# Kernel tuning notes

Hardware: AMD Instinct MI355X
Metric: run time of the kernel (lower is better)

## Reference

```python
"""One inference step (DEPTH layers) of a hybrid streaming encoder trunk.

Each layer (sandwich RMSNorm around every sub-layer):
  h = x + 0.5 * post1(SwiGLU_1(pre1(x)))                 macaron half-step FFN
  n = pre_mix(h); [z_a | x_b] = n @ w_in                  one combined input projection
  a = gMLP spatial gating over 128-position chunks       (4 head groups x 128 ch)
  b = S5 diagonal complex SSM + half-GLU                  (32 groups x 16 ch, P=64)
  h = h + post_mix(concat(norm(a), norm(b)) @ w_out)      one output projection
  y = h + 0.5 * post2(SwiGLU_2(pre2(h)))                 macaron half-step FFN

Inputs:
  x_prompt (BATCH, SEQ, D_MODEL): first SEQ frames of BATCH new streams.
  x_sample (DEC_BATCH, DEC_SEQ, D_MODEL): next frames of DEC_BATCH running streams
     (positions PAST_LEN..PAST_LEN+DEC_SEQ-1; PAST_LEN is a multiple of 128).
  state_ssm_re, state_ssm_im (DEPTH, DEC_BATCH, B_GROUPS, B_STATE): carried S5 state.
  followed by the per-layer weights (leading DEPTH axis).

Returns the tuple
  (y_prompt (BATCH, SEQ, D_MODEL),
   y_sample (DEC_BATCH, DEC_SEQ, D_MODEL),
   state_ssm_re_prompt (DEPTH, BATCH, B_GROUPS, B_STATE),
   state_ssm_im_prompt (DEPTH, BATCH, B_GROUPS, B_STATE),
   state_ssm_re_sample (DEPTH, DEC_BATCH, B_GROUPS, B_STATE),
   state_ssm_im_sample (DEPTH, DEC_BATCH, B_GROUPS, B_STATE),
   state_gmlp_v_sample (DEPTH, DEC_BATCH, DEC_SEQ, A_WIDTH))
The prompt leaves no gMLP rows (SEQ ends on a 128-chunk boundary); the sample
frames open a new 128-chunk, so their normalised v rows are the new gMLP state.
"""
import math
import jax, jax.numpy as jnp
from jax import lax

D_MODEL = 1024
BATCH = 2
SEQ = 16384
DEPTH = 1
DEC_BATCH = 8
DEC_SEQ = 16

CHUNK = 64
D_FF = 2816
A_WIDTH = 512
A_HEADS = 4
A_HEAD_DIM = A_WIDTH // A_HEADS
A_CHUNK = 128
B_WIDTH = 512
B_GROUP = 16
B_GROUPS = B_WIDTH // B_GROUP
B_STATE = 64
D_MIX = A_WIDTH + B_WIDTH
D_IN = 2 * A_WIDTH + B_WIDTH
EPS = 1e-6
DT_MIN = 1e-3
DT_MAX = 1e-1


def _rmsnorm(x, g):
    xf = x.astype(jnp.float32)
    y = xf * lax.rsqrt(jnp.mean(xf * xf, axis=-1, keepdims=True) + EPS)
    return (y * g.astype(jnp.float32)).astype(x.dtype)


def _swiglu(x, w_gate, w_up, w_down):
    return (jax.nn.silu(x @ w_gate) * (x @ w_up)) @ w_down


def _gmlp_mixer(z, g_v, w_s, b_s):
    bsz, length, _ = z.shape
    z = jax.nn.gelu(z)
    u, v = jnp.split(z, 2, axis=-1)
    v = _rmsnorm(v.reshape(bsz, length, A_HEADS, A_HEAD_DIM), g_v.reshape(A_HEADS, A_HEAD_DIM))
    c = min(length, A_CHUNK)
    mask = jnp.tril(jnp.ones((c, c), dtype=bool))
    ws = jnp.where(mask, w_s[:, :c, :c], 0)
    vc = v.reshape(bsz, length // c, c, A_HEADS, A_HEAD_DIM)
    s = jnp.einsum('hts,bnshd->bnthd', ws, vc) + b_s[:, :c].T[None, None, :, :, None]
    out = u * s.reshape(bsz, length, A_WIDTH)
    return out, v.reshape(bsz, length, A_WIDTH)


def _s5_mixer(xb, s0, lam_re, lam_im, log_dt, b_re, b_im, c_re, c_im, d_skip, w_glu, b_glu):
    bsz, length, _ = xb.shape
    f32 = jnp.float32
    lam = lax.complex(lam_re.astype(f32), lam_im.astype(f32))
    dt = jnp.exp(log_dt.astype(f32))[:, None]
    lam_bar = jnp.exp(lam * dt)
    b_bar = ((lam_bar - 1.0) / lam)[:, :, None] * lax.complex(b_re.astype(f32), b_im.astype(f32))
    c_mat = lax.complex(c_re.astype(f32), c_im.astype(f32))
    u = xb.astype(f32).reshape(bsz, length, B_GROUPS, B_GROUP)
    bu = jnp.einsum('gpn,blgn->blgp', b_bar, u.astype(jnp.complex64))
    bu = bu.at[:, 0].add(lam_bar[None] * s0)
    a = jnp.broadcast_to(lam_bar, bu.shape)

    def combine(left, right):
        a_l, b_l = left
        a_r, b_r = right
        return a_l * a_r, a_r * b_l + b_r

    _, states = lax.associative_scan(combine, (a, bu), axis=1)
    y = jnp.einsum('gnp,blgp->blgn', c_mat, states).real + d_skip.astype(f32).reshape(B_GROUPS, B_GROUP) * u
    y = jax.nn.gelu(y.reshape(bsz, length, B_WIDTH))
    y = y * jax.nn.sigmoid(y @ w_glu.astype(f32) + b_glu.astype(f32))
    return y.astype(xb.dtype), states[:, -1]


def _layer(x, s0, g_ffn1_pre, w_ffn1_gate, w_ffn1_up, w_ffn1_down, g_ffn1_post,
           g_mix_pre, w_in, gmlp_g_v, gmlp_w_s, gmlp_b_s,
           s5_lam_re, s5_lam_im, s5_log_dt, s5_b_re, s5_b_im, s5_c_re, s5_c_im, s5_d,
           s5_w_glu, s5_b_glu, g_a_out, g_b_out, w_out, g_mix_post,
           g_ffn2_pre, w_ffn2_gate, w_ffn2_up, w_ffn2_down, g_ffn2_post):
    h = x + 0.5 * _rmsnorm(_swiglu(_rmsnorm(x, g_ffn1_pre), w_ffn1_gate, w_ffn1_up, w_ffn1_down), g_ffn1_post)
    proj = _rmsnorm(h, g_mix_pre) @ w_in
    a_out, v_rows = _gmlp_mixer(proj[..., :2 * A_WIDTH], gmlp_g_v, gmlp_w_s, gmlp_b_s)
    b_out, s_last = _s5_mixer(proj[..., 2 * A_WIDTH:], s0, s5_lam_re, s5_lam_im, s5_log_dt,
                              s5_b_re, s5_b_im, s5_c_re, s5_c_im, s5_d, s5_w_glu, s5_b_glu)
    mixed = jnp.concatenate([_rmsnorm(a_out, g_a_out), _rmsnorm(b_out, g_b_out)], axis=-1) @ w_out
    h = h + _rmsnorm(mixed, g_mix_post)
    h = h + 0.5 * _rmsnorm(_swiglu(_rmsnorm(h, g_ffn2_pre), w_ffn2_gate, w_ffn2_up, w_ffn2_down), g_ffn2_post)
    return h, v_rows, s_last


def setup_inputs(seed: int = 0) -> dict:
    key = jax.random.key(seed)
    ks = iter(jax.random.split(key, 64))
    f32 = jnp.float32

    def nrm(shape, scale):
        return scale * jax.random.normal(next(ks), shape, f32)

    def gain(n):
        return 1.0 + nrm((DEPTH, n), 0.02)

    L = DEPTH
    inp = {}
    inp['x_prompt'] = nrm((BATCH, SEQ, D_MODEL), 1.0)
    inp['x_sample'] = nrm((DEC_BATCH, DEC_SEQ, D_MODEL), 1.0)
    inp['state_ssm_re'] = nrm((L, DEC_BATCH, B_GROUPS, B_STATE), 0.1)
    inp['state_ssm_im'] = nrm((L, DEC_BATCH, B_GROUPS, B_STATE), 0.1)
    inp['g_ffn1_pre'] = gain(D_MODEL)
    inp['w_ffn1_gate'] = nrm((L, D_MODEL, D_FF), D_MODEL ** -0.5)
    inp['w_ffn1_up'] = nrm((L, D_MODEL, D_FF), D_MODEL ** -0.5)
    inp['w_ffn1_down'] = nrm((L, D_FF, D_MODEL), D_FF ** -0.5)
    inp['g_ffn1_post'] = gain(D_MODEL)
    inp['g_mix_pre'] = gain(D_MODEL)
    inp['w_in'] = nrm((L, D_MODEL, D_IN), D_MODEL ** -0.5)
    inp['gmlp_g_v'] = gain(A_WIDTH)
    inp['gmlp_w_s'] = nrm((L, A_HEADS, A_CHUNK, A_CHUNK), A_CHUNK ** -0.5)
    inp['gmlp_b_s'] = 1.0 + nrm((L, A_HEADS, A_CHUNK), 0.02)
    inp['s5_lam_re'] = -0.5 + nrm((L, B_GROUPS, B_STATE), 0.01)
    inp['s5_lam_im'] = jnp.pi * jnp.arange(B_STATE, dtype=f32) + nrm((L, B_GROUPS, B_STATE), 0.01)
    inp['s5_log_dt'] = jax.random.uniform(next(ks), (L, B_GROUPS), f32, math.log(DT_MIN), math.log(DT_MAX))
    inp['s5_b_re'] = nrm((L, B_GROUPS, B_STATE, B_GROUP), (2.0 * B_GROUP) ** -0.5)
    inp['s5_b_im'] = nrm((L, B_GROUPS, B_STATE, B_GROUP), (2.0 * B_GROUP) ** -0.5)
    inp['s5_c_re'] = nrm((L, B_GROUPS, B_GROUP, B_STATE), (2.0 * B_STATE) ** -0.5)
    inp['s5_c_im'] = nrm((L, B_GROUPS, B_GROUP, B_STATE), (2.0 * B_STATE) ** -0.5)
    inp['s5_d'] = nrm((L, B_WIDTH), 1.0)
    inp['s5_w_glu'] = nrm((L, B_WIDTH, B_WIDTH), B_WIDTH ** -0.5)
    inp['s5_b_glu'] = nrm((L, B_WIDTH), 0.02)
    inp['g_a_out'] = gain(A_WIDTH)
    inp['g_b_out'] = gain(B_WIDTH)
    inp['w_out'] = nrm((L, D_MIX, D_MODEL), D_MIX ** -0.5)
    inp['g_mix_post'] = gain(D_MODEL)
    inp['g_ffn2_pre'] = gain(D_MODEL)
    inp['w_ffn2_gate'] = nrm((L, D_MODEL, D_FF), D_MODEL ** -0.5)
    inp['w_ffn2_up'] = nrm((L, D_MODEL, D_FF), D_MODEL ** -0.5)
    inp['w_ffn2_down'] = nrm((L, D_FF, D_MODEL), D_FF ** -0.5)
    inp['g_ffn2_post'] = gain(D_MODEL)
    return inp


def reference(x_prompt, x_sample, state_ssm_re, state_ssm_im,
              g_ffn1_pre, w_ffn1_gate, w_ffn1_up, w_ffn1_down, g_ffn1_post,
              g_mix_pre, w_in, gmlp_g_v, gmlp_w_s, gmlp_b_s,
              s5_lam_re, s5_lam_im, s5_log_dt, s5_b_re, s5_b_im, s5_c_re, s5_c_im, s5_d,
              s5_w_glu, s5_b_glu, g_a_out, g_b_out, w_out, g_mix_post,
              g_ffn2_pre, w_ffn2_gate, w_ffn2_up, w_ffn2_down, g_ffn2_post):
    if x_sample.shape[1] > CHUNK:
        raise ValueError('a later-chunk request holds at most CHUNK frames')
    weights = (g_ffn1_pre, w_ffn1_gate, w_ffn1_up, w_ffn1_down, g_ffn1_post,
               g_mix_pre, w_in, gmlp_g_v, gmlp_w_s, gmlp_b_s,
               s5_lam_re, s5_lam_im, s5_log_dt, s5_b_re, s5_b_im, s5_c_re, s5_c_im, s5_d,
               s5_w_glu, s5_b_glu, g_a_out, g_b_out, w_out, g_mix_post,
               g_ffn2_pre, w_ffn2_gate, w_ffn2_up, w_ffn2_down, g_ffn2_post)
    y_p, y_s = x_prompt, x_sample
    fin_p_list, fin_s_list, v_s_list = [], [], []
    for l in range(DEPTH):
        lw = [w[l] for w in weights]
        s0_p = jnp.zeros((x_prompt.shape[0], B_GROUPS, B_STATE), jnp.complex64)
        s0_s = lax.complex(state_ssm_re[l].astype(jnp.float32), state_ssm_im[l].astype(jnp.float32))
        y_p, _, fin_p = _layer(y_p, s0_p, *lw)
        y_s, v_s, fin_s = _layer(y_s, s0_s, *lw)
        fin_p_list.append(fin_p)
        fin_s_list.append(fin_s)
        v_s_list.append(v_s)
    fin_p = jnp.stack(fin_p_list)
    fin_s = jnp.stack(fin_s_list)
    sdt = state_ssm_re.dtype
    state_ssm_re_prompt = fin_p.real.astype(sdt)
    state_ssm_im_prompt = fin_p.imag.astype(sdt)
    state_ssm_re_sample = fin_s.real.astype(sdt)
    state_ssm_im_sample = fin_s.imag.astype(sdt)
    state_gmlp_v_sample = jnp.stack(v_s_list)
    return (y_p, y_s, state_ssm_re_prompt, state_ssm_im_prompt, state_ssm_re_sample, state_ssm_im_sample, state_gmlp_v_sample)
```

## Files before the change

kernel.hip:

```cpp
#include <hip/hip_runtime.h>
#include <hip/hip_cooperative_groups.h>
#include <cstdio>
#include <cstdint>
namespace cg = cooperative_groups;
__device__ __forceinline__ int fresh_tid() { int t = (int)threadIdx.x; asm volatile("" : "+v"(t)); return t; }
namespace pg8 {
#define PG8_LAS __attribute__((address_space(3)))
typedef unsigned short bf16_t;
typedef short bf16x8 __attribute__((ext_vector_type(8)));
typedef float f32x4 __attribute__((ext_vector_type(4)));
typedef unsigned u32x4 __attribute__((ext_vector_type(4)));
constexpr int BM = 256, BK = 64, HALF = 128, HTB = HALF * BK * 2  , STAGE_BYTES = 8 * HTB, NXCD = 8, WGM = 8;

__host__ __device__ __forceinline__ int lds_byte(int r, int c) { const int st = (r >> 4) * 2 + (c >> 5), rr = r & 15, cc = c & 31, ob = rr * 64 + cc * 2; return st * 1024 + (ob ^ (((ob >> 9) & 1) << 5)); }
__host__ __device__ __forceinline__ void stage_rc(int b, int& R, int& C) { const int st = b / 1024, sb = b % 1024, swz = sb ^ (((sb >> 9) & 1) << 5); R = (st >> 1) * 16 + swz / 64; C = (st & 1) * 32 + (swz % 64) / 2; }
__host__ __device__ __forceinline__ int perm32(int rho) { const int n = rho >> 4, i = rho & 15; return 8 * (i >> 2) + 4 * n + (i & 3); }

struct Unit { int pm, pn; };
struct Gemm { const bf16_t* A; const bf16_t* Bt; int M, N, K; };

struct StaticOrder {
    int nM, nN, nwg, G, c;
    __host__ __device__ void init(int M, int N, int G_, int c_) { nM = M / BM; nN = N / BM; nwg = nM * nN; G = G_; c = c_; }
    __host__ __device__ bool next(int i, Unit& u) const {
// ... 52 lines not shown
#pragma unroll
                        for (int j = 0; j < 4; ++j) { v0[j] = gelu_t(v0[j]); v1[j] = gelu_t(v1[j]); } } }
                    if (MODE == 2) {
                        const u32x4 y = *(const u32x4*)(Y + row * ldy + col);
                        v0 = v0 + b0; v1 = v1 + b1;
                        v0[0] = bf_lo(y.x) * sigmoid_f(v0[0]); v0[1] = bf_hi(y.x) * sigmoid_f(v0[1]); v0[2] = bf_lo(y.y) * sigmoid_f(v0[2]); v0[3] = bf_hi(y.y) * sigmoid_f(v0[3]);
                        v1[0] = bf_lo(y.z) * sigmoid_f(v1[0]); v1[1] = bf_hi(y.z) * sigmoid_f(v1[1]); v1[2] = bf_lo(y.w) * sigmoid_f(v1[2]); v1[3] = bf_hi(y.w) * sigmoid_f(v1[3]);
                    }
                    u32x4 w; w.x = cvt_pk_bf16(v0[0], v0[1]); w.y = cvt_pk_bf16(v0[2], v0[3]); w.z = cvt_pk_bf16(v1[0], v1[1]); w.w = cvt_pk_bf16(v1[2], v1[3]);
                    *(u32x4*)(O + row * ldc + col) = w;
                }
        }
    }
};

template <class Epi, class Sched, bool ALIGN_EPI = false, bool SP2 = false>
__device__ __forceinline__ void gemm_phase(PG8_LAS unsigned char* lds, const Gemm g, const Sched& S, const Epi& E) {
    const int tid = fresh_tid(), wid = __builtin_amdgcn_readfirstlane(tid >> 6), lane = tid & 63, wr = wid >> 2, wc = wid & 3, fr = lane & 15, fq = lane >> 4;
    const int K = g.K, nt = K / BK;
    unsigned voffA[2], voffB[2];
#pragma unroll
    for (int i = 0; i < 2; ++i) { int R, C; stage_rc(tid * 16 + i * 8192, R, C); const int Rb = Epi::PERM ? ((R & ~31) + perm32(R & 31)) : R;
        voffA[i] = (unsigned)(R * K + C) * 2u; voffB[i] = (unsigned)(Rb * K + C) * 2u; }
    const size_t kstep = (size_t)(BK * 2);
    const size_t hstep = (size_t)HALF * K * 2;
    const size_t tstep = 2 * hstep;
    const unsigned ldsw = (unsigned)wid * 1024u;
    const int aoff = lds_byte(wr * 64 + fr, fq * 8), boff = lds_byte(wc * 32 + fr, fq * 8);
#define PG8_SA(b, h) (((b) * 2 + (h)) * HTB)
#define PG8_SB(b, h) ((4 + (b) * 2 + (h)) * HTB)
// ... 97 lines not shown
#undef PG8_MMA
#undef PG8_WAIT_V
#undef PG8_WAIT_L
#undef PG8_BAR
#undef PG8_SCHED
}
}

constexpr int DM = 1024, SEQ = 16384, NBATCH = 2, MPROMPT = NBATCH * SEQ, DEC_B = 8, DEC_S = 16;
constexpr int M = MPROMPT + DEC_B * DEC_S;
constexpr int MPAD = 33024;
constexpr int DFF = 2816, DIN = 1536, AW = 512, BWD = 512, NG = 32, NP = 64, GN = 16;
constexpr int NTILE = M / 128;
constexpr float EPS = 1e-6f;
constexpr int NWAVES = 8, NTHREADS = 512;

constexpr size_t MiB = 1u << 20;
constexpr size_t WS_WGU1 = 1 * MiB, WS_WD1 = 12 * MiB, WS_WIN = 18 * MiB, WS_WGLU = 21 * MiB, WS_WOUT = 22 * MiB, WS_WGU2 = 24 * MiB, WS_WD2 = 35 * MiB;
constexpr size_t WS_WEFF = 41 * MiB, WS_BB = 42 * MiB, WS_CM = 42 * MiB + 131072, WS_LAM = 42 * MiB + 262144, WS_E = 43 * MiB;
constexpr size_t WS_XN = 48 * MiB, WS_D = 113 * MiB, WS_H = 178 * MiB, WS_Z = 178 * MiB, WS_YB = 275 * MiB, WS_MIX = 356 * MiB, WS_CR = 421 * MiB, WS_END = 426 * MiB;
static_assert(WS_XN + (size_t)MPAD * DM * 2 <= WS_D && WS_D + (size_t)MPAD * DM * 2 <= WS_H && WS_H + (size_t)MPAD * DFF * 2 <= WS_MIX, "ws map");
static_assert(WS_Z + (size_t)MPAD * DIN * 2 <= WS_YB && WS_YB + (size_t)MPAD * BWD * 2 <= WS_H + (size_t)MPAD * DFF * 2 && WS_MIX + (size_t)MPAD * DM * 2 <= WS_CR && WS_CR + (size_t)NTILE * NG * NP * 8 <= WS_END, "ws map 2");
static_assert(WS_E + (size_t)NTILE * NG * NP * 8 <= WS_XN, "ws map 3");

constexpr size_t OFF_Y = 0, OFF_SRE_P = (size_t)M * DM, OFF_SIM_P = OFF_SRE_P + NBATCH * NG * NP, OFF_SRE_S = OFF_SIM_P + NBATCH * NG * NP,
                 OFF_SIM_S = OFF_SRE_S + DEC_B * NG * NP, OFF_V_S = OFF_SIM_S + DEC_B * NG * NP;

constexpr int GEMM_LDS = 131072;
constexpr int S5_ROW = 132;
constexpr int S5_WAVE_BYTES = 32 * S5_ROW * 4;
constexpr int VT_STRIDE = 136;
constexpr int LDS_BYTES = 147456;
static_assert(NWAVES * (S5_WAVE_BYTES + 1024) <= LDS_BYTES - 64 && 128 * VT_STRIDE * 2 + 4096 <= LDS_BYTES - 64, "lds map");

// ... 9 lines not shown

using pg8::cvt_pk_bf16; using pg8::bf_lo; using pg8::bf_hi; using pg8::gelu_t;

__device__ __forceinline__ float wave_sum(float v) {
#pragma unroll
    for (int o = 1; o < 64; o <<= 1) v += __shfl_xor(v, o);
    return v;
}
__device__ __forceinline__ unsigned cvt_pk_nv(float lo, float hi) { unsigned r; asm("v_cvt_pk_bf16_f32 %0, %1, %2" : "=v"(r) : "v"(lo), "v"(hi)); return r; }
__device__ __forceinline__ bf16 f2bf(float f) { return (bf16)(cvt_pk_nv(f, 0.f) & 0xffffu); }


__device__ __forceinline__ double dexp(double x) {
    const double y = x * (1.0 / 256.0); double t = 1.0;
#pragma unroll
    for (int i = 12; i >= 1; --i) t = 1.0 + t * y / (double)i;
#pragma unroll
    for (int i = 0; i < 8; ++i) t = t * t;
    return t;
}
__device__ __forceinline__ void dsincos(double x, double& s, double& c) {
    const double twopi = 6.283185307179586476925286766559;
    const double k = rint(x / twopi); const double r = x - k * twopi, r2 = r * r;
    double ts = r, tc = 1.0; s = r; c = 1.0;
#pragma unroll
    for (int i = 1; i <= 15; ++i) { tc = -tc * r2 / (double)((2 * i - 1) * (2 * i)); ts = -ts * r2 / (double)((2 * i) * (2 * i + 1)); c += tc; s += ts; }
}

typedef const float* cfp_t;
typedef __attribute__((address_space(4))) cfp_t const* kin_t;
__device__ __forceinline__ const float* karg_in(int i) {
    auto k = __builtin_amdgcn_kernarg_segment_ptr();
    asm volatile("" : "+s"(k));
    return ((kin_t)k)[i];
}
struct Ctx {
    __device__ __forceinline__ const float* in(int i) const { return karg_in(i); }
    __device__ __forceinline__ float* out() const { return (float*)karg_in(33); }
    __device__ __forceinline__ unsigned char* ws() const { return (unsigned char*)karg_in(34); }
#define WSP(name, T, off) __device__ __forceinline__ T* name() const { return (T*)(ws() + (off)); }
    WSP(Wgu1, bf16, WS_WGU1) WSP(Wd1, bf16, WS_WD1) WSP(Win, bf16, WS_WIN) WSP(Wglu, bf16, WS_WGLU) WSP(Wout, bf16, WS_WOUT) WSP(Wgu2, bf16, WS_WGU2) WSP(Wd2, bf16, WS_WD2)
    WSP(Weff, bf16, WS_WEFF) WSP(BB, bf16, WS_BB) WSP(CM, bf16, WS_CM) WSP(XN, bf16, WS_XN) WSP(D, bf16, WS_D) WSP(H, bf16, WS_H) WSP(Z, bf16, WS_Z) WSP(YB, bf16, WS_YB) WSP(MIX, bf16, WS_MIX)
    WSP(LAM, float, WS_LAM) WSP(E, float, WS_E)
#undef WSP
};

__device__ __forceinline__ void p0_transpose_item(const float* W, int N, bf16* WT, int K, int k0, int n0, int drow0, LAS float* scr, int lane) {
#pragma unroll 8
    for (int i = 0; i < 32; ++i) { const int kk = 2 * i + (lane >> 5); scr[kk * 33 + (lane & 31)] = W[(size_t)(k0 + kk) * N + n0 + (lane & 31)]; }
    LDS_FENCE();
    const int c = lane & 7;
#pragma unroll
    for (int j = 0; j < 4; ++j) { const int n = (lane >> 3) + 8 * j; const LAS float* s = scr + (8 * c) * 33 + n;
        v4u o; o.x = cvt_pk_bf16(s[0 * 33], s[1 * 33]); o.y = cvt_pk_bf16(s[2 * 33], s[3 * 33]); o.z = cvt_pk_bf16(s[4 * 33], s[5 * 33]); o.w = cvt_pk_bf16(s[6 * 33], s[7 * 33]);
        *(v4u*)(WT + (size_t)(drow0 + n) * K + k0 + 8 * c) = o; }
    LDS_FENCE();
}
__device__ __forceinline__ void p0_matrix_item(const float* W, int K, int N, bf16* WT, int mode, int item, LAS float* scr, int lane) {
    const int nblk = N / 32, kb = item / nblk, nb = item % nblk, n0 = 32 * nb;
    const int drow0 = (mode == 0) ? n0 : (256 * (n0 / 128) + (n0 % 128) + (mode == 2 ? 128 : 0));
    p0_transpose_item(W, N, WT, K, 64 * kb, n0, drow0, scr, lane);
}
__device__ __forceinline__ const float* xrow_ptr(const Ctx& C, int row) { return row < MPROMPT ? C.in(0) + (size_t)row * DM : C.in(1) + (size_t)(row - MPROMPT) * DM; }

__device__ __forceinline__ void row_xn(const float* xrow, const float* g, bf16* orow, int lane) {
    v4f v[4]; float s = 0.f;
#pragma unroll
    for (int j = 0; j < 4; ++j) { v[j] = *(const v4f*)(xrow + 4 * lane + 256 * j); s += (v[j].x * v[j].x + v[j].y * v[j].y) + (v[j].z * v[j].z + v[j].w * v[j].w); }
    const float r = rsqrtf(wave_sum(s) * (1.f / DM) + EPS);
#pragma unroll
    for (int j = 0; j < 4; ++j) { const v4f gg = *(const v4f*)(g + 4 * lane + 256 * j); const v4f o = v[j] * r * gg;
        v2u w; w.x = cvt_pk_bf16(o.x, o.y); w.y = cvt_pk_bf16(o.z, o.w); *(v2u*)(orow + 4 * lane + 256 * j) = w; }
}
__device__ __forceinline__ void row_res(const float* base, const bf16* drow, const float* gpost, float scale, float* out, const float* gnext, bf16* xn, int lane) {
    v4f d[4]; float s = 0.f;
#pragma unroll
    for (int j = 0; j < 4; ++j) { const v2u w = *(const v2u*)(drow + 4 * lane + 256 * j); d[j] = (v4f){bf_lo(w.x), bf_hi(w.x), bf_lo(w.y), bf_hi(w.y)};
        s += (d[j].x * d[j].x + d[j].y * d[j].y) + (d[j].z * d[j].z + d[j].w * d[j].w); }
    const float r1 = rsqrtf(wave_sum(s) * (1.f / DM) + EPS) * scale; float s2 = 0.f;
#pragma unroll
    for (int j = 0; j < 4; ++j) { const v4f b = *(const v4f*)(base + 4 * lane + 256 * j); const v4f gp = *(const v4f*)(gpost + 4 * lane + 256 * j);
        d[j] = b + d[j] * r1 * gp; s2 += (d[j].x * d[j].x + d[j].y * d[j].y) + (d[j].z * d[j].z + d[j].w * d[j].w);
        *(v4f*)(out + 4 * lane + 256 * j) = d[j]; }
    if (xn) {
        const float r2 = rsqrtf(wave_sum(s2) * (1.f / DM) + EPS);
#pragma unroll
        for (int j = 0; j < 4; ++j) { const v4f gg = *(const v4f*)(gnext + 4 * lane + 256 * j); const v4f o = d[j] * r2 * gg;
            v2u w; w.x = cvt_pk_bf16(o.x, o.y); w.y = cvt_pk_bf16(o.z, o.w); *(v2u*)(xn + 4 * lane + 256 * j) = w; }
    }
}
__device__ __forceinline__ void row_norm512(bf16* row, const float* g, int lane) {
    const v4u w = *(const v4u*)(row + 8 * lane);
    float v[8] = {bf_lo(w.x), bf_hi(w.x), bf_lo(w.y), bf_hi(w.y), bf_lo(w.z), bf_hi(w.z), bf_lo(w.w), bf_hi(w.w)};
    float s = 0.f;
#pragma unroll
    for (int i = 0; i < 8; ++i) s += v[i] * v[i];
    const float r = rsqrtf(wave_sum(s) * (1.f / 512.f) + EPS);
    const v4f g0 = *(const v4f*)(g + 8 * lane), g1 = *(const v4f*)(g + 8 * lane + 4);
    v4u o; o.x = cvt_pk_bf16(v[0] * r * g0.x, v[1] * r * g0.y); o.y = cvt_pk_bf16(v[2] * r * g0.z, v[3] * r * g0.w);
    o.z = cvt_pk_bf16(v[4] * r * g1.x, v[5] * r * g1.y); o.w = cvt_pk_bf16(v[6] * r * g1.z, v[7] * r * g1.w);
    *(v4u*)(row + 8 * lane) = o;
}

__device__ __forceinline__ void p0_prologue(const Ctx& C, LAS unsigned char* lds, int wave, int lane, int tid) {
    LAS float* scr = (LAS float*)(lds + wave * 16384);
    const int gw = blockIdx.x * NWAVES + wave, NGW = gridDim.x * NWAVES;
    constexpr int I_GU = (DM / 64) * (DFF / 32), I_D = (DFF / 64) * (DM / 32), I_IN = (DM / 64) * (DIN / 32), I_GLU = (BWD / 64) * (BWD / 32), I_OUT = (DM / 64) * (DM / 32);
    constexpr int NITEMS = 4 * I_GU + 2 * I_D + I_IN + I_GLU + I_OUT;
    for (int it = gw; it < NITEMS; it += NGW) {
        int r = it;
        if (r < I_GU) { p0_matrix_item(C.in(5), DM, DFF, C.Wgu1(), 1, r, scr, lane); continue; } r -= I_GU;
        if (r < I_GU) { p0_matrix_item(C.in(6), DM, DFF, C.Wgu1(), 2, r, scr, lane); continue; } r -= I_GU;
        if (r < I_GU) { p0_matrix_item(C.in(29), DM, DFF, C.Wgu2(), 1, r, scr, lane); continue; } r -= I_GU;
        if (r < I_GU) { p0_matrix_item(C.in(30), DM, DFF, C.Wgu2(), 2, r, scr, lane); continue; } r -= I_GU;
        if (r < I_D) { p0_matrix_item(C.in(7), DFF, DM, C.Wd1(), 0, r, scr, lane); continue; } r -= I_D;
        if (r < I_D) { p0_matrix_item(C.in(31), DFF, DM, C.Wd2(), 0, r, scr, lane); continue; } r -= I_D;
        if (r < I_IN) { p0_matrix_item(C.in(10), DM, DIN, C.Win(), 0, r, scr, lane); continue; } r -= I_IN;
        if (r < I_GLU) { p0_matrix_item(C.in(22), BWD, BWD, C.Wglu(), 0, r, scr, lane); continue; } r -= I_GLU;
        p0_matrix_item(C.in(26), DM, DM, C.Wout(), 0, r, scr, lane);
    }
    for (int m = gw; m < M; m += NGW) row_xn(xrow_ptr(C, m), C.in(4), C.XN() + (size_t)m * DM, lane);
    const int gt = blockIdx.x * NTHREADS + tid, NGT = gridDim.x * NTHREADS;
    for (int idx = gt; idx < NG * NP; idx += NGT) {
        const int g = idx / NP, p = idx % NP;
        const double lr = (double)C.in(14)[idx], li = (double)C.in(15)[idx], dt = dexp((double)C.in(16)[g]);
        double s1, c1, s8, c8; dsincos(li * dt, s1, c1); dsincos(li * dt * 128.0, s8, c8);
        const double er = dexp(lr * dt), lbr = er * c1, lbi = er * s1;
        const double e8 = dexp(lr * dt * 128.0), l8r = e8 * c8, l8i = e8 * s8;
        C.LAM()[0 * 2048 + idx] = (float)lbr; C.LAM()[1 * 2048 + idx] = (float)lbi; C.LAM()[2 * 2048 + idx] = (float)l8r; C.LAM()[3 * 2048 + idx] = (float)l8i;
        const double a = lbr - 1.0, b = lbi, den = lr * lr + li * li, cr = (a * lr + b * li) / den, ci = (b * lr - a * li) / den;
        for (int n = 0; n < GN; ++n) {
            const double br = (double)C.in(17)[(size_t)idx * GN + n], bi = (double)C.in(18)[(size_t)idx * GN + n];
            C.BB()[((size_t)g * 128 + 2 * p) * GN + n] = f2bf((float)(cr * br - ci * bi));
            C.BB()[((size_t)g * 128 + 2 * p + 1) * GN + n] = f2bf((float)(cr * bi + ci * br));
            C.CM()[((size_t)g * GN + n) * 128 + 2 * p] = f2bf(C.in(19)[((size_t)g * GN + n) * NP + p]);
            C.CM()[((size_t)g * GN + n) * 128 + 2 * p + 1] = f2bf(-C.in(20)[((size_t)g * GN + n) * NP + p]);
        }
    }
// ... 281 lines not shown
            if (og + 1u == (tg + 1u) * nx) xb_add(&bar[XB_TOPGEN], 1u);
            else XB_SPIN(xb_ld(&bar[XB_TOPGEN]) == tg, bar);
            __builtin_amdgcn_fence(__ATOMIC_ACQUIRE, "agent");
            xb_add(&bar[XB_XGEN(b.x)], 1u);
            asm volatile("s_waitcnt vmcnt(0)" ::: "memory");
        } else {
            XB_SPIN(xb_ld(&bar[XB_XGEN(b.x)]) == gen, bar);
            __builtin_amdgcn_fence(__ATOMIC_ACQUIRE, "agent");
            asm volatile("s_waitcnt vmcnt(0)" ::: "memory");
        }
    }
    __syncthreads();
}

template <int MODE>
__device__ __forceinline__ void small_gemm(LAS unsigned char* lds, const bf16* A, const bf16* Bt, int N, int K, bf16* O, int ldc, int act_cols, const float* bias, const bf16* Yv, int ldy) {
    FTID; const int wave = WAVE, lane = LANE, tl = lane & 31, hh = lane >> 5;
    LAS float* red = (LAS float*)lds;
    const int nct = N / 32, nitems = 4 * nct, kw = K / 8, nks = kw / 16;
    for (int item = BX; item < nitems; item += GSZ) {
        const int rt = item & 3, ct = item >> 2;
        const int hc = 32 * ct + tl;
        const int brow = (MODE == 3) ? (256 * (hc >> 7) + (hc & 127)) : hc;
        const bf16* ap = A + (size_t)(32 * rt + tl) * K + wave * kw + 8 * hh;
        const bf16* bp = Bt + (size_t)brow * K + wave * kw + 8 * hh;
        v16f acc0, acc1;
#pragma unroll
        for (int r = 0; r < 16; ++r) { acc0[r] = 0.f; acc1[r] = 0.f; }
#pragma unroll 4
        for (int ks = 0; ks < nks; ++ks) {
            const bfx8 a = *(const bfx8*)(ap + 16 * ks);
// ... 34 lines not shown
#endif

__global__ void __launch_bounds__(NTHREADS, 2) fwd_kernel(Args args) {
    extern __shared__ __attribute__((aligned(16))) unsigned char lds_raw[];
    cg::grid_group grid = cg::this_grid();
    LAS unsigned char* lds = (LAS unsigned char*)lds_raw;
    Ctx C;
    if (threadIdx.x < 16) ((volatile LAS unsigned*)(lds + MISC_OFF))[threadIdx.x] = 0u;
    __syncthreads();
    (void)xcd_barrier_post((unsigned*)(C.ws() + WS_CTL), (volatile LAS unsigned*)(lds + MISC_OFF));
#define XBAR() do { XcdBarrier b_; b_.bar = (unsigned*)(C.ws() + WS_CTL); b_.x = xb_xcc_id(); b_.st = (volatile LAS unsigned*)(lds + MISC_OFF); xcd_barrier(b_); } while (0)
    { FTID; p0_prologue(C, lds, WAVE, LANE, TID); }
    grid.sync();
    { pg8::Gemm g{C.XN(), C.Wgu1(), MPROMPT, 2 * DFF, DM}; pg8::StaticOrder S; S.init(MPROMPT, 2 * DFF, GSZ, BX); pg8::EpiSwiglu E{C.H(), DFF};
      pg8::gemm_phase<pg8::EpiSwiglu, pg8::StaticOrder, true, true>(lds, g, S, E); }
    small_gemm<3>(lds, C.XN() + (size_t)MPROMPT * DM, C.Wgu1(), DFF, DM, C.H() + (size_t)MPROMPT * DFF, DFF, 0, nullptr, nullptr, 0);
    XBAR();
    { pg8::Gemm g{C.H(), C.Wd1(), MPROMPT, DM, DFF}; pg8::StaticOrder S; S.init(MPROMPT, DM, GSZ, BX); pg8::EpiBf16<0> E{C.D(), DM, 0, nullptr, nullptr, 0};
      pg8::gemm_phase<pg8::EpiBf16<0>, pg8::StaticOrder, true, true>(lds, g, S, E); }
    small_gemm<0>(lds, C.H() + (size_t)MPROMPT * DFF, C.Wd1(), DM, DFF, C.D() + (size_t)MPROMPT * DM, DM, 0, nullptr, nullptr, 0);
    XBAR();
    { FTID; for (int m = GWV; m < M; m += NGWV) row_res(xrow_ptr(C, m), C.D() + (size_t)m * DM, C.in(8), 0.5f, C.out() + (size_t)m * DM, C.in(9), C.XN() + (size_t)m * DM, LANE); }
    XBAR();
    { pg8::Gemm g{C.XN(), C.Win(), MPROMPT, DIN, DM}; pg8::StaticOrder S; S.init(MPROMPT, DIN, GSZ, BX); pg8::EpiBf16<1> E{C.Z(), DIN, 2 * AW, nullptr, nullptr, 0};
      pg8::gemm_phase<pg8::EpiBf16<1>, pg8::StaticOrder, true, true>(lds, g, S, E); }
    small_gemm<1>(lds, C.XN() + (size_t)MPROMPT * DM, C.Win(), DIN, DM, C.Z() + (size_t)MPROMPT * DIN, DIN, 2 * AW, nullptr, nullptr, 0);
    XBAR();
    { FTID; for (int T = BX; T < NTILE - 1; T += GSZ) {
        s5_tile<false>(C, T, 0, 4, lds, WAVE, LANE);
        __syncthreads();
        gmlp_tile(C, T, lds, WAVE, LANE, TID);
    } }
    XBAR();
    { FTID; for (int T = BX; T < NTILE - 1; T += GSZ) s5_tile<true>(C, T, 0, 4, lds, WAVE, LANE);
      if (BX >= 1 && BX <= 4) s5_tile<true>(C, NTILE - 1, BX - 1, BX, lds, WAVE, LANE);
      if (BX == 0) { __syncthreads(); gmlp_tile(C, NTILE - 1, lds, WAVE, LANE, TID); } }
    XBAR();
    { pg8::Gemm g{C.YB(), C.Wglu(), MPROMPT, BWD, BWD}; pg8::StaticOrder S; S.init(MPROMPT, BWD, GSZ, BX); pg8::EpiBf16<2> E{C.MIX() + AW, DM, 0, C.in(23), C.YB(), BWD};
      pg8::gemm_phase<pg8::EpiBf16<2>, pg8::StaticOrder, true, true>(lds, g, S, E); }
    small_gemm<2>(lds, C.YB() + (size_t)MPROMPT * BWD, C.Wglu(), BWD, BWD, C.MIX() + (size_t)MPROMPT * DM + AW, DM, 0, C.in(23), C.YB() + (size_t)MPROMPT * BWD, BWD);
    XBAR();
    { FTID; for (int m = GWV; m < M; m += NGWV) row_norm512(C.MIX() + (size_t)m * DM + AW, C.in(25), LANE); }
    XBAR();
    { pg8::Gemm g{C.MIX(), C.Wout(), MPROMPT, DM, DM}; pg8::StaticOrder S; S.init(MPROMPT, DM, GSZ, BX); pg8::EpiBf16<0> E{C.D(), DM, 0, nullptr, nullptr, 0};
      pg8::gemm_phase<pg8::EpiBf16<0>, pg8::StaticOrder, true, true>(lds, g, S, E); }
    small_gemm<0>(lds, C.MIX() + (size_t)MPROMPT * DM, C.Wout(), DM, DM, C.D() + (size_t)MPROMPT * DM, DM, 0, nullptr, nullptr, 0);
    XBAR();
    { FTID; for (int m = GWV; m < M; m += NGWV) row_res(C.out() + (size_t)m * DM, C.D() + (size_t)m * DM, C.in(27), 1.0f, C.out() + (size_t)m * DM, C.in(28), C.XN() + (size_t)m * DM, LANE); }
    XBAR();
    { pg8::Gemm g{C.XN(), C.Wgu2(), MPROMPT, 2 * DFF, DM}; pg8::StaticOrder S; S.init(MPROMPT, 2 * DFF, GSZ, BX); pg8::EpiSwiglu E{C.H(), DFF};
      pg8::gemm_phase<pg8::EpiSwiglu, pg8::StaticOrder, true, true>(lds, g, S, E); }
    small_gemm<3>(lds, C.XN() + (size_t)MPROMPT * DM, C.Wgu2(), DFF, DM, C.H() + (size_t)MPROMPT * DFF, DFF, 0, nullptr, nullptr, 0);
    XBAR();
    { pg8::Gemm g{C.H(), C.Wd2(), MPROMPT, DM, DFF}; pg8::StaticOrder S; S.init(MPROMPT, DM, GSZ, BX); pg8::EpiBf16<0> E{C.D(), DM, 0, nullptr, nullptr, 0};
      pg8::gemm_phase<pg8::EpiBf16<0>, pg8::StaticOrder, true, true>(lds, g, S, E); }
    small_gemm<0>(lds, C.H() + (size_t)MPROMPT * DFF, C.Wd2(), DM, DFF, C.D() + (size_t)MPROMPT * DM, DM, 0, nullptr, nullptr, 0);
    XBAR();
    { FTID; for (int m = GWV; m < M; m += NGWV) row_res(C.out() + (size_t)m * DM, C.D() + (size_t)m * DM, C.in(32), 0.5f, C.out() + (size_t)m * DM, nullptr, nullptr, LANE); }
}

extern "C" void kernel_launch(void* const* d_in, const int* in_sizes, int n_in, void* d_out, int out_size, void* d_ws, size_t ws_size, hipStream_t stream) {
    static int grid = 0;
    if (grid == 0) {
        if (n_in != 33 || ws_size < WS_END) { fprintf(stderr, "kernel_launch: unexpected n_in %d / ws %zu\n", n_in, ws_size); grid = -1; return; }
        int dev = 0, cus = 0, per_cu = 0;
        hipGetDevice(&dev);
        hipDeviceGetAttribute(&cus, hipDeviceAttributeMultiprocessorCount, dev);
        hipFuncSetAttribute((const void*)fwd_kernel, hipFuncAttributeMaxDynamicSharedMemorySize, LDS_BYTES);
        hipOccupancyMaxActiveBlocksPerMultiprocessor(&per_cu, (const void*)fwd_kernel, NTHREADS, LDS_BYTES);
        if (per_cu < 1) { fprintf(stderr, "kernel_launch: occupancy query says %d blocks per CU\n", per_cu); per_cu = 1; }
        grid = cus * per_cu;
    }
    if (grid < 0) return;
// ... 9 lines not shown
```

Before: 1.759 ms.

## Fold RMSNorm gains into weights and carry residual as bf16 with row scale

The pre-norm gains are multiplied into the transposed weight matrices during weight preparation. The intermediate residual stream is then stored only as the unit-normalised bf16 XN plus a per-row rms scale, so fp32 output rows are no longer written and re-read between sub-layers; fp32 is written once, at the end. Row-wise residual/norm passes now handle four rows per wave for more memory-level parallelism. Double-precision divides in the S5 setup become reciprocal multiplies, and that setup is limited to eight threads per block. Keeping the residual in bf16 loses precision, and an unused null epilogue is also added.

New measurement: 1.586 ms. 9.8% less time.

```diff
diff --git a/kernel.hip b/kernel.hip
--- a/kernel.hip
+++ b/kernel.hip
@@ -90,6 +90,22 @@
     }
 };
 
+struct EpiNull {
+    static constexpr bool PERM = true, AFTER_DRAIN = false;
+    bf16_t* O;
+    __device__ __forceinline__ void operator()(const f32x4 (&acc)[2][2][4][2], const Unit& u, int wr, int wc, int fr, int fq) const {
+        float s = 0.f;
+#pragma unroll
+        for (int ai = 0; ai < 2; ++ai)
+#pragma unroll
+            for (int bj = 0; bj < 2; ++bj)
+#pragma unroll
+                for (int m = 0; m < 4; ++m)
+#pragma unroll
+                    for (int n = 0; n < 2; ++n) s += (acc[ai][bj][m][n][0] + acc[ai][bj][m][n][1]) + (acc[ai][bj][m][n][2] + acc[ai][bj][m][n][3]);
+        if (s == 12345.678f) O[u.pm + wr + wc + fr + fq] = 1;
+    }
+};
 template <class Epi, class Sched, bool ALIGN_EPI = false, bool SP2 = false>
 __device__ __forceinline__ void gemm_phase(PG8_LAS unsigned char* lds, const Gemm g, const Sched& S, const Epi& E) {
     const int tid = fresh_tid(), wid = __builtin_amdgcn_readfirstlane(tid >> 6), lane = tid & 63, wr = wid >> 2, wc = wid & 3, fr = lane & 15, fq = lane >> 4;
@@ -217,10 +233,11 @@
 constexpr int NTILE = M / 128;
 constexpr float EPS = 1e-6f;
 constexpr int NWAVES = 8, NTHREADS = 512;
+constexpr int RR = 4;
 
 constexpr size_t MiB = 1u << 20;
 constexpr size_t WS_WGU1 = 1 * MiB, WS_WD1 = 12 * MiB, WS_WIN = 18 * MiB, WS_WGLU = 21 * MiB, WS_WOUT = 22 * MiB, WS_WGU2 = 24 * MiB, WS_WD2 = 35 * MiB;
-constexpr size_t WS_WEFF = 41 * MiB, WS_BB = 42 * MiB, WS_CM = 42 * MiB + 131072, WS_LAM = 42 * MiB + 262144, WS_E = 43 * MiB;
+constexpr size_t WS_WEFF = 41 * MiB, WS_BB = 42 * MiB, WS_CM = 42 * MiB + 131072, WS_LAM = 42 * MiB + 262144, WS_RS = 42 * MiB + 524288, WS_E = 43 * MiB;
 constexpr size_t WS_XN = 48 * MiB, WS_D = 113 * MiB, WS_H = 178 * MiB, WS_Z = 178 * MiB, WS_YB = 275 * MiB, WS_MIX = 356 * MiB, WS_CR = 421 * MiB, WS_END = 426 * MiB;
 static_assert(WS_XN + (size_t)MPAD * DM * 2 <= WS_D && WS_D + (size_t)MPAD * DM * 2 <= WS_H && WS_H + (size_t)MPAD * DFF * 2 <= WS_MIX, "ws map");
 static_assert(WS_Z + (size_t)MPAD * DIN * 2 <= WS_YB && WS_YB + (size_t)MPAD * BWD * 2 <= WS_H + (size_t)MPAD * DFF * 2 && WS_MIX + (size_t)MPAD * DM * 2 <= WS_CR && WS_CR + (size_t)NTILE * NG * NP * 8 <= WS_END, "ws map 2");
@@ -260,17 +277,17 @@
 __device__ __forceinline__ double dexp(double x) {
     const double y = x * (1.0 / 256.0); double t = 1.0;
 #pragma unroll
-    for (int i = 12; i >= 1; --i) t = 1.0 + t * y / (double)i;
+    for (int i = 12; i >= 1; --i) t = 1.0 + t * y * (1.0 / (double)i);
 #pragma unroll
     for (int i = 0; i < 8; ++i) t = t * t;
     return t;
 }
 __device__ __forceinline__ void dsincos(double x, double& s, double& c) {
     const double twopi = 6.283185307179586476925286766559;
-    const double k = rint(x / twopi); const double r = x - k * twopi, r2 = r * r;
+    const double k = rint(x * (1.0 / twopi)); const double r = x - k * twopi, r2 = r * r;
     double ts = r, tc = 1.0; s = r; c = 1.0;
 #pragma unroll
-    for (int i = 1; i <= 15; ++i) { tc = -tc * r2 / (double)((2 * i - 1) * (2 * i)); ts = -ts * r2 / (double)((2 * i) * (2 * i + 1)); c += tc; s += ts; }
+    for (int i = 1; i <= 15; ++i) { tc = -tc * r2 * (1.0 / (double)((2 * i - 1) * (2 * i))); ts = -ts * r2 * (1.0 / (double)((2 * i) * (2 * i + 1))); c += tc; s += ts; }
 }
 
 typedef const float* cfp_t;
@@ -287,13 +304,20 @@
 #define WSP(name, T, off) __device__ __forceinline__ T* name() const { return (T*)(ws() + (off)); }
     WSP(Wgu1, bf16, WS_WGU1) WSP(Wd1, bf16, WS_WD1) WSP(Win, bf16, WS_WIN) WSP(Wglu, bf16, WS_WGLU) WSP(Wout, bf16, WS_WOUT) WSP(Wgu2, bf16, WS_WGU2) WSP(Wd2, bf16, WS_WD2)
     WSP(Weff, bf16, WS_WEFF) WSP(BB, bf16, WS_BB) WSP(CM, bf16, WS_CM) WSP(XN, bf16, WS_XN) WSP(D, bf16, WS_D) WSP(H, bf16, WS_H) WSP(Z, bf16, WS_Z) WSP(YB, bf16, WS_YB) WSP(MIX, bf16, WS_MIX)
-    WSP(LAM, float, WS_LAM) WSP(E, float, WS_E)
+    WSP(LAM, float, WS_LAM) WSP(E, float, WS_E) WSP(RS, float, WS_RS)
 #undef WSP
 };
 
-__device__ __forceinline__ void p0_transpose_item(const float* W, int N, bf16* WT, int K, int k0, int n0, int drow0, LAS float* scr, int lane) {
-#pragma unroll 8
-    for (int i = 0; i < 32; ++i) { const int kk = 2 * i + (lane >> 5); scr[kk * 33 + (lane & 31)] = W[(size_t)(k0 + kk) * N + n0 + (lane & 31)]; }
+__device__ __forceinline__ void p0_transpose_item(const float* W, const float* gk, int N, bf16* WT, int K, int k0, int n0, int drow0, LAS float* scr, int lane) {
+    float wv[32];
+#pragma unroll
+    for (int i = 0; i < 32; ++i) wv[i] = W[(size_t)(k0 + 2 * i + (lane >> 5)) * N + n0 + (lane & 31)];
+    if (gk) {
+#pragma unroll
+        for (int i = 0; i < 32; ++i) wv[i] *= gk[k0 + 2 * i + (lane >> 5)];
+    }
+#pragma unroll
+    for (int i = 0; i < 32; ++i) scr[(2 * i + (lane >> 5)) * 33 + (lane & 31)] = wv[i];
     LDS_FENCE();
     const int c = lane & 7;
 #pragma unroll
@@ -302,37 +326,81 @@
         *(v4u*)(WT + (size_t)(drow0 + n) * K + k0 + 8 * c) = o; }
     LDS_FENCE();
 }
-__device__ __forceinline__ void p0_matrix_item(const float* W, int K, int N, bf16* WT, int mode, int item, LAS float* scr, int lane) {
+__device__ __forceinline__ void p0_matrix_item(const float* W, const float* gk, int K, int N, bf16* WT, int mode, int item, LAS float* scr, int lane) {
     const int nblk = N / 32, kb = item / nblk, nb = item % nblk, n0 = 32 * nb;
     const int drow0 = (mode == 0) ? n0 : (256 * (n0 / 128) + (n0 % 128) + (mode == 2 ? 128 : 0));
-    p0_transpose_item(W, N, WT, K, 64 * kb, n0, drow0, scr, lane);
+    p0_transpose_item(W, gk, N, WT, K, 64 * kb, n0, drow0, scr, lane);
 }
 __device__ __forceinline__ const float* xrow_ptr(const Ctx& C, int row) { return row < MPROMPT ? C.in(0) + (size_t)row * DM : C.in(1) + (size_t)(row - MPROMPT) * DM; }
 
-__device__ __forceinline__ void row_xn(const float* xrow, const float* g, bf16* orow, int lane) {
-    v4f v[4]; float s = 0.f;
-#pragma unroll
-    for (int j = 0; j < 4; ++j) { v[j] = *(const v4f*)(xrow + 4 * lane + 256 * j); s += (v[j].x * v[j].x + v[j].y * v[j].y) + (v[j].z * v[j].z + v[j].w * v[j].w); }
-    const float r = rsqrtf(wave_sum(s) * (1.f / DM) + EPS);
-#pragma unroll
-    for (int j = 0; j < 4; ++j) { const v4f gg = *(const v4f*)(g + 4 * lane + 256 * j); const v4f o = v[j] * r * gg;
-        v2u w; w.x = cvt_pk_bf16(o.x, o.y); w.y = cvt_pk_bf16(o.z, o.w); *(v2u*)(orow + 4 * lane + 256 * j) = w; }
-}
-__device__ __forceinline__ void row_res(const float* base, const bf16* drow, const float* gpost, float scale, float* out, const float* gnext, bf16* xn, int lane) {
-    v4f d[4]; float s = 0.f;
-#pragma unroll
-    for (int j = 0; j < 4; ++j) { const v2u w = *(const v2u*)(drow + 4 * lane + 256 * j); d[j] = (v4f){bf_lo(w.x), bf_hi(w.x), bf_lo(w.y), bf_hi(w.y)};
-        s += (d[j].x * d[j].x + d[j].y * d[j].y) + (d[j].z * d[j].z + d[j].w * d[j].w); }
-    const float r1 = rsqrtf(wave_sum(s) * (1.f / DM) + EPS) * scale; float s2 = 0.f;
-#pragma unroll
-    for (int j = 0; j < 4; ++j) { const v4f b = *(const v4f*)(base + 4 * lane + 256 * j); const v4f gp = *(const v4f*)(gpost + 4 * lane + 256 * j);
-        d[j] = b + d[j] * r1 * gp; s2 += (d[j].x * d[j].x + d[j].y * d[j].y) + (d[j].z * d[j].z + d[j].w * d[j].w);
-        *(v4f*)(out + 4 * lane + 256 * j) = d[j]; }
-    if (xn) {
-        const float r2 = rsqrtf(wave_sum(s2) * (1.f / DM) + EPS);
-#pragma unroll
-        for (int j = 0; j < 4; ++j) { const v4f gg = *(const v4f*)(gnext + 4 * lane + 256 * j); const v4f o = d[j] * r2 * gg;
-            v2u w; w.x = cvt_pk_bf16(o.x, o.y); w.y = cvt_pk_bf16(o.z, o.w); *(v2u*)(xn + 4 * lane + 256 * j) = w; }
+__device__ __forceinline__ v4f ld4_f32(const float* p) { return *(const v4f*)p; }
+__device__ __forceinline__ v4f ld4_bf16(const bf16* p) { const v2u w = *(const v2u*)p; return (v4f){bf_lo(w.x), bf_hi(w.x), bf_lo(w.y), bf_hi(w.y)}; }
+__device__ __forceinline__ void st4_bf16(bf16* p, v4f o) { v2u w; w.x = cvt_pk_nv(o.x, o.y); w.y = cvt_pk_nv(o.z, o.w); *(v2u*)p = w; }
+__device__ __forceinline__ float ssq4(v4f v) { return (v.x * v.x + v.y * v.y) + (v.z * v.z + v.w * v.w); }
+template <int R>
+__device__ __forceinline__ void rows_x0(const Ctx& C, int m0, int stride, int lane) {
+    v4f v[R][4]; float ss[R]; int mr[R]; bool ok[R];
+#pragma unroll
+    for (int r = 0; r < R; ++r) { mr[r] = m0 + r * stride; ok[r] = mr[r] < M; const float* x = xrow_ptr(C, ok[r] ? mr[r] : m0);
+#pragma unroll
+        for (int j = 0; j < 4; ++j) v[r][j] = ld4_f32(x + 4 * lane + 256 * j); }
+    bf16* XN = C.XN();
+#pragma unroll
+    for (int r = 0; r < R; ++r) { float s = 0.f;
+#pragma unroll
+        for (int j = 0; j < 4; ++j) s += ssq4(v[r][j]);
+        ss[r] = s; }
+#pragma unroll
+    for (int r = 0; r < R; ++r) ss[r] = rsqrtf(wave_sum(ss[r]) * (1.f / DM) + EPS);
+#pragma unroll
+    for (int r = 0; r < R; ++r)
+#pragma unroll
+        for (int j = 0; j < 4; ++j) if (ok[r]) st4_bf16(XN + (size_t)mr[r] * DM + 4 * lane + 256 * j, v[r][j] * ss[r]);
+}
+template <int R, bool BASE_F32, bool OUT_F32>
+__device__ __forceinline__ void rows_res(const Ctx& C, int m0, int stride, const float* gpost, float scale, int lane) {
+    v4f d[R][4], b[R][4]; int mr[R]; bool ok[R]; float r1[R];
+    const bf16* D = C.D(); bf16* XN = C.XN();
+#pragma unroll
+    for (int r = 0; r < R; ++r) { mr[r] = m0 + r * stride; ok[r] = mr[r] < M; const int mm = ok[r] ? mr[r] : m0;
+#pragma unroll
+        for (int j = 0; j < 4; ++j) d[r][j] = ld4_bf16(D + (size_t)mm * DM + 4 * lane + 256 * j);
+        if (BASE_F32) { const float* x = xrow_ptr(C, mm);
+#pragma unroll
+            for (int j = 0; j < 4; ++j) b[r][j] = ld4_f32(x + 4 * lane + 256 * j);
+        } else { const float inv = C.RS()[mm];
+#pragma unroll
+            for (int j = 0; j < 4; ++j) b[r][j] = ld4_bf16(XN + (size_t)mm * DM + 4 * lane + 256 * j) * inv;
+        } }
+#pragma unroll
+    for (int r = 0; r < R; ++r) { float s = 0.f;
+#pragma unroll
+        for (int j = 0; j < 4; ++j) s += ssq4(d[r][j]);
+        r1[r] = s; }
+#pragma unroll
+    for (int r = 0; r < R; ++r) r1[r] = rsqrtf(wave_sum(r1[r]) * (1.f / DM) + EPS) * scale;
+#pragma unroll
+    for (int j = 0; j < 4; ++j) { const v4f gp = ld4_f32(gpost + 4 * lane + 256 * j);
+#pragma unroll
+        for (int r = 0; r < R; ++r) d[r][j] = b[r][j] + d[r][j] * r1[r] * gp; }
+    if (OUT_F32) { float* Y = C.out();
+#pragma unroll
+        for (int r = 0; r < R; ++r)
+#pragma unroll
+            for (int j = 0; j < 4; ++j) if (ok[r]) *(v4f*)(Y + (size_t)mr[r] * DM + 4 * lane + 256 * j) = d[r][j];
+    } else { float* rs = C.RS(); float t[R];
+#pragma unroll
+        for (int r = 0; r < R; ++r) { float s = 0.f;
+#pragma unroll
+            for (int j = 0; j < 4; ++j) s += ssq4(d[r][j]);
+            t[r] = s; }
+#pragma unroll
+        for (int r = 0; r < R; ++r) t[r] = wave_sum(t[r]) * (1.f / DM) + EPS;
+#pragma unroll
+        for (int r = 0; r < R; ++r) { const float rstd = rsqrtf(t[r]);
+#pragma unroll
+            for (int j = 0; j < 4; ++j) if (ok[r]) st4_bf16(XN + (size_t)mr[r] * DM + 4 * lane + 256 * j, d[r][j] * rstd);
+            if (lane == 0 && ok[r]) rs[mr[r]] = sqrtf(t[r]); }
     }
 }
 __device__ __forceinline__ void row_norm512(bf16* row, const float* g, int lane) {
@@ -355,19 +423,19 @@
     constexpr int NITEMS = 4 * I_GU + 2 * I_D + I_IN + I_GLU + I_OUT;
     for (int it = gw; it < NITEMS; it += NGW) {
         int r = it;
-        if (r < I_GU) { p0_matrix_item(C.in(5), DM, DFF, C.Wgu1(), 1, r, scr, lane); continue; } r -= I_GU;
-        if (r < I_GU) { p0_matrix_item(C.in(6), DM, DFF, C.Wgu1(), 2, r, scr, lane); continue; } r -= I_GU;
-        if (r < I_GU) { p0_matrix_item(C.in(29), DM, DFF, C.Wgu2(), 1, r, scr, lane); continue; } r -= I_GU;
-        if (r < I_GU) { p0_matrix_item(C.in(30), DM, DFF, C.Wgu2(), 2, r, scr, lane); continue; } r -= I_GU;
-        if (r < I_D) { p0_matrix_item(C.in(7), DFF, DM, C.Wd1(), 0, r, scr, lane); continue; } r -= I_D;
-        if (r < I_D) { p0_matrix_item(C.in(31), DFF, DM, C.Wd2(), 0, r, scr, lane); continue; } r -= I_D;
-        if (r < I_IN) { p0_matrix_item(C.in(10), DM, DIN, C.Win(), 0, r, scr, lane); continue; } r -= I_IN;
-        if (r < I_GLU) { p0_matrix_item(C.in(22), BWD, BWD, C.Wglu(), 0, r, scr, lane); continue; } r -= I_GLU;
-        p0_matrix_item(C.in(26), DM, DM, C.Wout(), 0, r, scr, lane);
-    }
-    for (int m = gw; m < M; m += NGW) row_xn(xrow_ptr(C, m), C.in(4), C.XN() + (size_t)m * DM, lane);
+        if (r < I_GU) { p0_matrix_item(C.in(5), C.in(4), DM, DFF, C.Wgu1(), 1, r, scr, lane); continue; } r -= I_GU;
+        if (r < I_GU) { p0_matrix_item(C.in(6), C.in(4), DM, DFF, C.Wgu1(), 2, r, scr, lane); continue; } r -= I_GU;
+        if (r < I_GU) { p0_matrix_item(C.in(29), C.in(28), DM, DFF, C.Wgu2(), 1, r, scr, lane); continue; } r -= I_GU;
+        if (r < I_GU) { p0_matrix_item(C.in(30), C.in(28), DM, DFF, C.Wgu2(), 2, r, scr, lane); continue; } r -= I_GU;
+        if (r < I_D) { p0_matrix_item(C.in(7), nullptr, DFF, DM, C.Wd1(), 0, r, scr, lane); continue; } r -= I_D;
+        if (r < I_D) { p0_matrix_item(C.in(31), nullptr, DFF, DM, C.Wd2(), 0, r, scr, lane); continue; } r -= I_D;
+        if (r < I_IN) { p0_matrix_item(C.in(10), C.in(9), DM, DIN, C.Win(), 0, r, scr, lane); continue; } r -= I_IN;
+        if (r < I_GLU) { p0_matrix_item(C.in(22), nullptr, BWD, BWD, C.Wglu(), 0, r, scr, lane); continue; } r -= I_GLU;
+        p0_matrix_item(C.in(26), nullptr, DM, DM, C.Wout(), 0, r, scr, lane);
+    }
+    for (int m = gw; m < M; m += 4 * NGW) rows_x0<4>(C, m, NGW, lane);
     const int gt = blockIdx.x * NTHREADS + tid, NGT = gridDim.x * NTHREADS;
-    for (int idx = gt; idx < NG * NP; idx += NGT) {
+    for (int idx = (tid < 8 ? blockIdx.x * 8 + tid : NG * NP); idx < NG * NP; idx += gridDim.x * 8) {
         const int g = idx / NP, p = idx % NP;
         const double lr = (double)C.in(14)[idx], li = (double)C.in(15)[idx], dt = dexp((double)C.in(16)[g]);
         double s1, c1, s8, c8; dsincos(li * dt, s1, c1); dsincos(li * dt * 128.0, s8, c8);
@@ -679,7 +747,7 @@
 }
 
 template <int MODE>
-__device__ __forceinline__ void small_gemm(LAS unsigned char* lds, const bf16* A, const bf16* Bt, int N, int K, bf16* O, int ldc, int act_cols, const float* bias, const bf16* Yv, int ldy) {
+__device__ __forceinline__ void small_gemm(LAS unsigned char* lds, const bf16* A, const bf16* Bt, int N, int K, bf16* O, int ldc, int act_cols, const float* bias, const bf16* Yv, int ldy, const float* rs) {
     FTID; const int wave = WAVE, lane = LANE, tl = lane & 31, hh = lane >> 5;
     LAS float* red = (LAS float*)lds;
     const int nct = N / 32, nitems = 4 * nct, kw = K / 8, nks = kw / 16;
@@ -744,17 +812,17 @@
     grid.sync();
     { pg8::Gemm g{C.XN(), C.Wgu1(), MPROMPT, 2 * DFF, DM}; pg8::StaticOrder S; S.init(MPROMPT, 2 * DFF, GSZ, BX); pg8::EpiSwiglu E{C.H(), DFF};
       pg8::gemm_phase<pg8::EpiSwiglu, pg8::StaticOrder, true, true>(lds, g, S, E); }
-    small_gemm<3>(lds, C.XN() + (size_t)MPROMPT * DM, C.Wgu1(), DFF, DM, C.H() + (size_t)MPROMPT * DFF, DFF, 0, nullptr, nullptr, 0);
+    small_gemm<3>(lds, C.XN() + (size_t)MPROMPT * DM, C.Wgu1(), DFF, DM, C.H() + (size_t)MPROMPT * DFF, DFF, 0, nullptr, nullptr, 0, C.RS() + MPROMPT);
     XBAR();
     { pg8::Gemm g{C.H(), C.Wd1(), MPROMPT, DM, DFF}; pg8::StaticOrder S; S.init(MPROMPT, DM, GSZ, BX); pg8::EpiBf16<0> E{C.D(), DM, 0, nullptr, nullptr, 0};
       pg8::gemm_phase<pg8::EpiBf16<0>, pg8::StaticOrder, true, true>(lds, g, S, E); }
-    small_gemm<0>(lds, C.H() + (size_t)MPROMPT * DFF, C.Wd1(), DM, DFF, C.D() + (size_t)MPROMPT * DM, DM, 0, nullptr, nullptr, 0);
-    XBAR();
-    { FTID; for (int m = GWV; m < M; m += NGWV) row_res(xrow_ptr(C, m), C.D() + (size_t)m * DM, C.in(8), 0.5f, C.out() + (size_t)m * DM, C.in(9), C.XN() + (size_t)m * DM, LANE); }
+    small_gemm<0>(lds, C.H() + (size_t)MPROMPT * DFF, C.Wd1(), DM, DFF, C.D() + (size_t)MPROMPT * DM, DM, 0, nullptr, nullptr, 0, nullptr);
+    XBAR();
+    { FTID; const float* gp = C.in(8); for (int m = GWV; m < M; m += RR * NGWV) rows_res<RR, true, false>(C, m, NGWV, gp, 0.5f, LANE); }
     XBAR();
     { pg8::Gemm g{C.XN(), C.Win(), MPROMPT, DIN, DM}; pg8::StaticOrder S; S.init(MPROMPT, DIN, GSZ, BX); pg8::EpiBf16<1> E{C.Z(), DIN, 2 * AW, nullptr, nullptr, 0};
       pg8::gemm_phase<pg8::EpiBf16<1>, pg8::StaticOrder, true, true>(lds, g, S, E); }
-    small_gemm<1>(lds, C.XN() + (size_t)MPROMPT * DM, C.Win(), DIN, DM, C.Z() + (size_t)MPROMPT * DIN, DIN, 2 * AW, nullptr, nullptr, 0);
+    small_gemm<1>(lds, C.XN() + (size_t)MPROMPT * DM, C.Win(), DIN, DM, C.Z() + (size_t)MPROMPT * DIN, DIN, 2 * AW, nullptr, nullptr, 0, C.RS() + MPROMPT);
     XBAR();
     { FTID; for (int T = BX; T < NTILE - 1; T += GSZ) {
         s5_tile<false>(C, T, 0, 4, lds, WAVE, LANE);
@@ -768,25 +836,25 @@
     XBAR();
     { pg8::Gemm g{C.YB(), C.Wglu(), MPROMPT, BWD, BWD}; pg8::StaticOrder S; S.init(MPROMPT, BWD, GSZ, BX); pg8::EpiBf16<2> E{C.MIX() + AW, DM, 0, C.in(23), C.YB(), BWD};
       pg8::gemm_phase<pg8::EpiBf16<2>, pg8::StaticOrder, true, true>(lds, g, S, E); }
-    small_gemm<2>(lds, C.YB() + (size_t)MPROMPT * BWD, C.Wglu(), BWD, BWD, C.MIX() + (size_t)MPROMPT * DM + AW, DM, 0, C.in(23), C.YB() + (size_t)MPROMPT * BWD, BWD);
-    XBAR();
-    { FTID; for (int m = GWV; m < M; m += NGWV) row_norm512(C.MIX() + (size_t)m * DM + AW, C.in(25), LANE); }
+    small_gemm<2>(lds, C.YB() + (size_t)MPROMPT * BWD, C.Wglu(), BWD, BWD, C.MIX() + (size_t)MPROMPT * DM + AW, DM, 0, C.in(23), C.YB() + (size_t)MPROMPT * BWD, BWD, nullptr);
+    XBAR();
+    { FTID; const float* gb = C.in(25); for (int m = GWV; m < M; m += NGWV) row_norm512(C.MIX() + (size_t)m * DM + AW, gb, LANE); }
     XBAR();
     { pg8::Gemm g{C.MIX(), C.Wout(), MPROMPT, DM, DM}; pg8::StaticOrder S; S.init(MPROMPT, DM, GSZ, BX); pg8::EpiBf16<0> E{C.D(), DM, 0, nullptr, nullptr, 0};
       pg8::gemm_phase<pg8::EpiBf16<0>, pg8::StaticOrder, true, true>(lds, g, S, E); }
-    small_gemm<0>(lds, C.MIX() + (size_t)MPROMPT * DM, C.Wout(), DM, DM, C.D() + (size_t)MPROMPT * DM, DM, 0, nullptr, nullptr, 0);
-    XBAR();
-    { FTID; for (int m = GWV; m < M; m += NGWV) row_res(C.out() + (size_t)m * DM, C.D() + (size_t)m * DM, C.in(27), 1.0f, C.out() + (size_t)m * DM, C.in(28), C.XN() + (size_t)m * DM, LANE); }
+    small_gemm<0>(lds, C.MIX() + (size_t)MPROMPT * DM, C.Wout(), DM, DM, C.D() + (size_t)MPROMPT * DM, DM, 0, nullptr, nullptr, 0, nullptr);
+    XBAR();
+    { FTID; const float* gp = C.in(27); for (int m = GWV; m < M; m += RR * NGWV) rows_res<RR, false, false>(C, m, NGWV, gp, 1.0f, LANE); }
     XBAR();
     { pg8::Gemm g{C.XN(), C.Wgu2(), MPROMPT, 2 * DFF, DM}; pg8::StaticOrder S; S.init(MPROMPT, 2 * DFF, GSZ, BX); pg8::EpiSwiglu E{C.H(), DFF};
       pg8::gemm_phase<pg8::EpiSwiglu, pg8::StaticOrder, true, true>(lds, g, S, E); }
-    small_gemm<3>(lds, C.XN() + (size_t)MPROMPT * DM, C.Wgu2(), DFF, DM, C.H() + (size_t)MPROMPT * DFF, DFF, 0, nullptr, nullptr, 0);
+    small_gemm<3>(lds, C.XN() + (size_t)MPROMPT * DM, C.Wgu2(), DFF, DM, C.H() + (size_t)MPROMPT * DFF, DFF, 0, nullptr, nullptr, 0, C.RS() + MPROMPT);
     XBAR();
     { pg8::Gemm g{C.H(), C.Wd2(), MPROMPT, DM, DFF}; pg8::StaticOrder S; S.init(MPROMPT, DM, GSZ, BX); pg8::EpiBf16<0> E{C.D(), DM, 0, nullptr, nullptr, 0};
       pg8::gemm_phase<pg8::EpiBf16<0>, pg8::StaticOrder, true, true>(lds, g, S, E); }
-    small_gemm<0>(lds, C.H() + (size_t)MPROMPT * DFF, C.Wd2(), DM, DFF, C.D() + (size_t)MPROMPT * DM, DM, 0, nullptr, nullptr, 0);
-    XBAR();
-    { FTID; for (int m = GWV; m < M; m += NGWV) row_res(C.out() + (size_t)m * DM, C.D() + (size_t)m * DM, C.in(32), 0.5f, C.out() + (size_t)m * DM, nullptr, nullptr, LANE); }
+    small_gemm<0>(lds, C.H() + (size_t)MPROMPT * DFF, C.Wd2(), DM, DFF, C.D() + (size_t)MPROMPT * DM, DM, 0, nullptr, nullptr, 0, nullptr);
+    XBAR();
+    { FTID; const float* gp = C.in(32); for (int m = GWV; m < M; m += RR * NGWV) rows_res<RR, false, true>(C, m, NGWV, gp, 0.5f, LANE); }
 }
 
 extern "C" void kernel_launch(void* const* d_in, const int* in_sizes, int n_in, void* d_out, int out_size, void* d_ws, size_t ws_size, hipStream_t stream) {
```
